# Kernel optimization log

Hardware: AMD Instinct MI355X
Metric: run time of the kernel (lower is better)

The kernel has to match this reference:

```python
import math
import jax, jax.numpy as jnp
from jax import lax

D_MODEL = 2048
BATCH = 4
SEQ = 2048
DEPTH = 2
DEC_BATCH = 128
DEC_SEQ = 4

N_MIXERS = 2
N_CONV_LAYERS = (DEPTH + 1) // 2
N_SSM_LAYERS = DEPTH // 2
N_META = 16
D_CONV = D_MODEL
CONV_WIDTH = 3
SSM_GROUP_WIDTH = 16
SSM_GROUPS = D_MODEL // SSM_GROUP_WIDTH
SSM_STATE = 64
D_FF = 4 * D_MODEL
NORM_EPS = 1e-6


def rmsnorm(x, g):
    x32 = x.astype(jnp.float32)
    y = x32 * lax.rsqrt(jnp.mean(x32 * x32, axis=-1, keepdims=True) + NORM_EPS)
    return (y * g.astype(jnp.float32)).astype(x.dtype)


def short_conv_mixer(u, conv_past, w_in, w_conv, w_out):
    L = u.shape[1]
    proj = u @ w_in
    b_gate, c_gate, h = jnp.split(proj, 3, axis=-1)
    v = (c_gate * h).astype(conv_past.dtype)
    vp = jnp.concatenate([conv_past, v], axis=1)
    conv = (w_conv[0] * vp[:, 0:L] + w_conv[1] * vp[:, 1:L + 1]
            + w_conv[2] * vp[:, 2:L + 2])
    out = (b_gate * conv) @ w_out
    new_past = vp[:, L:]
    return out.astype(u.dtype), new_past


def _scan_combine(e1, e2):
    a1r, a1i, b1r, b1i = e1
    a2r, a2i, b2r, b2i = e2
    ar = a2r * a1r - a2i * a1i
    ai = a2r * a1i + a2i * a1r
    br = a2r * b1r - a2i * b1i + b2r
    bi = a2r * b1i + a2i * b1r + b2i
    return (ar, ai, br, bi)


def s5_mixer(u, h0_re, h0_im, lam_re, lam_im, log_step, b_re, b_im, c_re, c_im, d_skip, w_a, w_b):
    bsz, L, _ = u.shape
    u32 = u.astype(jnp.float32).reshape(bsz, L, SSM_GROUPS, SSM_GROUP_WIDTH)
    dt = jnp.exp(log_step.astype(jnp.float32))[:, None]
    lr = lam_re.astype(jnp.float32)
    li = lam_im.astype(jnp.float32)
    mag = jnp.exp(lr * dt)
    abar_re = mag * jnp.cos(li * dt)
    abar_im = mag * jnp.sin(li * dt)
    nr = abar_re - 1.0
    ni = abar_im
    den = lr * lr + li * li
    q_re = (nr * lr + ni * li) / den
    q_im = (ni * lr - nr * li) / den
    br32 = b_re.astype(jnp.float32)
    bi32 = b_im.astype(jnp.float32)
    bbar_re = q_re[..., None] * br32 - q_im[..., None] * bi32
    bbar_im = q_re[..., None] * bi32 + q_im[..., None] * br32
    bu_re = jnp.einsum('btgc,gpc->btgp', u32, bbar_re)
    bu_im = jnp.einsum('btgc,gpc->btgp', u32, bbar_im)
    a_re = jnp.broadcast_to(abar_re, (1, L, SSM_GROUPS, SSM_STATE))
    a_im = jnp.broadcast_to(abar_im, (1, L, SSM_GROUPS, SSM_STATE))
    cum_ar, cum_ai, cum_br, cum_bi = lax.associative_scan(
        _scan_combine, (a_re, a_im, bu_re, bu_im), axis=1)
    h0r = h0_re.astype(jnp.float32)[:, None]
    h0i = h0_im.astype(jnp.float32)[:, None]
    h_re = cum_ar * h0r - cum_ai * h0i + cum_br
    h_im = cum_ar * h0i + cum_ai * h0r + cum_bi
    y = (jnp.einsum('gcp,btgp->btgc', c_re.astype(jnp.float32), h_re)
         - jnp.einsum('gcp,btgp->btgc', c_im.astype(jnp.float32), h_im)
         + d_skip.astype(jnp.float32).reshape(SSM_GROUPS, SSM_GROUP_WIDTH) * u32)
    y = y.reshape(bsz, L, D_MODEL)
    g = jax.nn.gelu(y)
    out = (g @ w_a.astype(jnp.float32)) * jax.nn.sigmoid(g @ w_b.astype(jnp.float32))
    return out.astype(u.dtype), h_re[:, -1].astype(h0_re.dtype), h_im[:, -1].astype(h0_im.dtype)


def sq_relu_mlp(x, w_up, w_down):
    h = jax.nn.relu(x @ w_up)
    return (h * h) @ w_down


def trunk(h, conv_past, ssm_re0, ssm_im0, norm_mixer, norm_mlp, norm_final,
          conv_w_in, conv_w, conv_w_out,
          ssm_lambda_re, ssm_lambda_im, ssm_log_step, ssm_b_re, ssm_b_im,
          ssm_c_re, ssm_c_im, ssm_d, ssm_glu_w_a, ssm_glu_w_b,
          mlp_w_up, mlp_w_down):
    new_conv, new_re, new_im = [], [], []
    for i in range(DEPTH):
        j = i // N_MIXERS
        hn = rmsnorm(h, norm_mixer[i])
        if i % N_MIXERS == 0:
            m, st = short_conv_mixer(hn, conv_past[j], conv_w_in[j], conv_w[j], conv_w_out[j])
            new_conv.append(st)
        else:
            m, sr, si = s5_mixer(hn, ssm_re0[j], ssm_im0[j], ssm_lambda_re[j], ssm_lambda_im[j],
                                 ssm_log_step[j], ssm_b_re[j], ssm_b_im[j], ssm_c_re[j], ssm_c_im[j],
                                 ssm_d[j], ssm_glu_w_a[j], ssm_glu_w_b[j])
            new_re.append(sr)
            new_im.append(si)
        h = h + m
        h = h + sq_relu_mlp(rmsnorm(h, norm_mlp[i]), mlp_w_up[i], mlp_w_down[i])
    h = rmsnorm(h, norm_final)
    return h, jnp.stack(new_conv), jnp.stack(new_re), jnp.stack(new_im)


def setup_inputs(seed: int = 0) -> dict:
    key = jax.random.key(seed)
    ks = jax.random.split(key, 32)
    f32 = jnp.float32
    nrm = lambda k, s, sc: (jax.random.normal(k, s, f32) * sc)
    x_prompt = nrm(ks[0], (BATCH, SEQ, D_MODEL), 1.0)
    x_sample = nrm(ks[1], (DEC_BATCH, DEC_SEQ, D_MODEL), 1.0)
    state_conv = nrm(ks[2], (N_CONV_LAYERS, DEC_BATCH, CONV_WIDTH - 1, D_CONV), 1.0)
    state_ssm_re = nrm(ks[3], (N_SSM_LAYERS, DEC_BATCH, SSM_GROUPS, SSM_STATE), 0.3)
    state_ssm_im = nrm(ks[4], (N_SSM_LAYERS, DEC_BATCH, SSM_GROUPS, SSM_STATE), 0.3)
    meta_tokens = nrm(ks[5], (N_META, D_MODEL), 1.0)
    norm_mixer = 1.0 + nrm(ks[6], (DEPTH, D_MODEL), 0.02)
    norm_mlp = 1.0 + nrm(ks[7], (DEPTH, D_MODEL), 0.02)
    norm_final = 1.0 + nrm(ks[8], (D_MODEL,), 0.02)
    conv_w_in = nrm(ks[9], (N_CONV_LAYERS, D_MODEL, 3 * D_CONV), D_MODEL ** -0.5)
    conv_w = nrm(ks[10], (N_CONV_LAYERS, CONV_WIDTH, D_CONV), CONV_WIDTH ** -0.5)
    conv_w_out = nrm(ks[11], (N_CONV_LAYERS, D_CONV, D_MODEL), D_CONV ** -0.5)
    n_idx = jnp.arange(SSM_STATE, dtype=f32)
    ssm_lambda_re = -0.5 + nrm(ks[12], (N_SSM_LAYERS, SSM_GROUPS, SSM_STATE), 0.01)
    ssm_lambda_im = math.pi * n_idx + nrm(ks[13], (N_SSM_LAYERS, SSM_GROUPS, SSM_STATE), 0.01)
    ssm_log_step = jax.random.uniform(ks[14], (N_SSM_LAYERS, SSM_GROUPS), f32,
                                      minval=math.log(1e-3), maxval=math.log(1e-1))
    bsc = (2.0 * SSM_GROUP_WIDTH) ** -0.5
    ssm_b_re = nrm(ks[15], (N_SSM_LAYERS, SSM_GROUPS, SSM_STATE, SSM_GROUP_WIDTH), bsc)
    ssm_b_im = nrm(ks[16], (N_SSM_LAYERS, SSM_GROUPS, SSM_STATE, SSM_GROUP_WIDTH), bsc)
    csc = 0.5
    ssm_c_re = nrm(ks[17], (N_SSM_LAYERS, SSM_GROUPS, SSM_GROUP_WIDTH, SSM_STATE), csc)
    ssm_c_im = nrm(ks[18], (N_SSM_LAYERS, SSM_GROUPS, SSM_GROUP_WIDTH, SSM_STATE), csc)
    ssm_d = nrm(ks[19], (N_SSM_LAYERS, D_MODEL), 1.0)
    ssm_glu_w_a = nrm(ks[20], (N_SSM_LAYERS, D_MODEL, D_MODEL), D_MODEL ** -0.5)
    ssm_glu_w_b = nrm(ks[21], (N_SSM_LAYERS, D_MODEL, D_MODEL), D_MODEL ** -0.5)
    mlp_w_up = nrm(ks[22], (DEPTH, D_MODEL, D_FF), D_MODEL ** -0.5)
    mlp_w_down = nrm(ks[23], (DEPTH, D_FF, D_MODEL), D_FF ** -0.5)
    return {
        "x_prompt": x_prompt, "x_sample": x_sample,
        "state_conv": state_conv, "state_ssm_re": state_ssm_re, "state_ssm_im": state_ssm_im,
        "meta_tokens": meta_tokens,
        "norm_mixer": norm_mixer, "norm_mlp": norm_mlp, "norm_final": norm_final,
        "conv_w_in": conv_w_in, "conv_w": conv_w, "conv_w_out": conv_w_out,
        "ssm_lambda_re": ssm_lambda_re, "ssm_lambda_im": ssm_lambda_im, "ssm_log_step": ssm_log_step,
        "ssm_b_re": ssm_b_re, "ssm_b_im": ssm_b_im, "ssm_c_re": ssm_c_re, "ssm_c_im": ssm_c_im,
        "ssm_d": ssm_d, "ssm_glu_w_a": ssm_glu_w_a, "ssm_glu_w_b": ssm_glu_w_b,
        "mlp_w_up": mlp_w_up, "mlp_w_down": mlp_w_down,
    }


def reference(x_prompt, x_sample, state_conv, state_ssm_re, state_ssm_im, meta_tokens,
              norm_mixer, norm_mlp, norm_final, conv_w_in, conv_w, conv_w_out,
              ssm_lambda_re, ssm_lambda_im, ssm_log_step, ssm_b_re, ssm_b_im,
              ssm_c_re, ssm_c_im, ssm_d, ssm_glu_w_a, ssm_glu_w_b, mlp_w_up, mlp_w_down):
    bp = x_prompt.shape[0]
    meta = jnp.broadcast_to(meta_tokens.astype(x_prompt.dtype)[None], (bp, N_META, D_MODEL))
    hp = jnp.concatenate([meta, x_prompt], axis=1)
    conv0 = jnp.zeros((N_CONV_LAYERS, bp, CONV_WIDTH - 1, D_CONV), state_conv.dtype)
    ssm0_re = jnp.zeros((N_SSM_LAYERS, bp, SSM_GROUPS, SSM_STATE), state_ssm_re.dtype)
    ssm0_im = jnp.zeros((N_SSM_LAYERS, bp, SSM_GROUPS, SSM_STATE), state_ssm_im.dtype)
    yp, conv_p, re_p, im_p = trunk(hp, conv0, ssm0_re, ssm0_im, norm_mixer, norm_mlp, norm_final,
                                   conv_w_in, conv_w, conv_w_out,
                                   ssm_lambda_re, ssm_lambda_im, ssm_log_step, ssm_b_re, ssm_b_im,
                                   ssm_c_re, ssm_c_im, ssm_d, ssm_glu_w_a, ssm_glu_w_b,
                                   mlp_w_up, mlp_w_down)
    y_prompt = yp[:, N_META:]
    y_sample, conv_s, re_s, im_s = trunk(x_sample, state_conv, state_ssm_re, state_ssm_im,
                                         norm_mixer, norm_mlp, norm_final,
                                         conv_w_in, conv_w, conv_w_out,
                                         ssm_lambda_re, ssm_lambda_im, ssm_log_step, ssm_b_re, ssm_b_im,
                                         ssm_c_re, ssm_c_im, ssm_d, ssm_glu_w_a, ssm_glu_w_b,
                                         mlp_w_up, mlp_w_down)
    return (y_prompt, y_sample, conv_p, re_p, im_p, conv_s, re_s, im_s)
```

## Files before the change

### kernel.hip

```cpp
#include <hip/hip_runtime.h>
#include <hip/hip_cooperative_groups.h>
#include <cstdio>
namespace cg = cooperative_groups;

#ifndef PHMASK
#define PHMASK 2047
#endif
#ifndef DBG_LAUNCH_MASK
#define DBG_LAUNCH_MASK 0x1FFF
#endif
#ifndef DBL_PHASE
#define DBL_PHASE -1
#define DBL_REPS 0
#endif
#ifndef N_LAUNCH_MODE
#define N_LAUNCH_MODE 1
#endif

#define LAS __attribute__((address_space(3)))
typedef unsigned short bf16_t;
typedef short bf16x8 __attribute__((ext_vector_type(8)));
typedef float f32x4 __attribute__((ext_vector_type(4)));
typedef float f32x2 __attribute__((ext_vector_type(2)));
typedef float f32x16 __attribute__((ext_vector_type(16)));
// ... 135 lines not shown
            PG8_LDA(At, 1, 1); PG8_STAGE(PG8_SA(1, 0), a3, voffA);
            PG8_BAR; PG8_WAIT_L(0); PG8_MMA(1, 0, At, B0); PG8_BAR; PG8_SCHED;
            PG8_STAGE(PG8_SB(1, 1), b3 + hstep, voffB);
            PG8_WAIT_V(6); PG8_BAR; PG8_MMA(1, 1, At, B1); PG8_BAR;
        }
        E(acc, cur, wr, wc, fr, fq);
        if (!has_next) break;
#pragma unroll
        for (int a = 0; a < 2; ++a)
#pragma unroll
            for (int b = 0; b < 2; ++b)
#pragma unroll
                for (int m = 0; m < 4; ++m)
#pragma unroll
                    for (int n = 0; n < 2; ++n) acc[a][b][m][n] = (f32x4){0.f, 0.f, 0.f, 0.f};
        cur = nxt; cA = nA; cB = nB; ++ui; nt = (cur.ks < 0 ? K : KS) / BK;
    }
    PG8_WAIT_V(0);
    if (wr == 0) PG8_BAR;
    PG8_BAR;
#undef PG8_SA
#undef PG8_SB
#undef PG8_STAGE
#undef PG8_LDA
#undef PG8_LDB
#undef PG8_MMA
#undef PG8_WAIT_V
#undef PG8_WAIT_L
#undef PG8_BAR
#undef PG8_SCHED
}
}

__device__ __forceinline__ u32x4 pack8(const f32x4 a, const f32x4 b) { u32x4 w; w.x = pk2(a[0], a[1]); w.y = pk2(a[2], a[3]); w.z = pk2(b[0], b[1]); w.w = pk2(b[2], b[3]); return w; }

struct EpiG1 {
    bf16_t* V; bf16_t* BG;
    __device__ __forceinline__ void operator()(const f32x4 (&acc)[2][2][4][2], const pg8::Unit& u, int wr, int wc, int fr, int fq) const {
        const int row0 = u.pm * 256 + wr * 64 + fr;
        if (u.pn < 16) {
            const int ch0 = 128 * u.pn + 32 * wc + 8 * fq;
#pragma unroll
            for (int ai = 0; ai < 2; ++ai)
#pragma unroll
                for (int m = 0; m < 4; ++m) { const size_t r = row0 + ai * 128 + m * 16;
                    *(u32x4*)(V + r * D + ch0) = pack8(acc[ai][0][m][0] * acc[ai][1][m][0], acc[ai][0][m][1] * acc[ai][1][m][1]); }
        } else {
            const int c0 = 256 * (u.pn - 16) + 32 * wc + 8 * fq;
#pragma unroll
            for (int ai = 0; ai < 2; ++ai)
#pragma unroll
                for (int m = 0; m < 4; ++m) { const size_t r = row0 + ai * 128 + m * 16;
#pragma unroll
                    for (int bj = 0; bj < 2; ++bj) *(u32x4*)(BG + r * D + c0 + 128 * bj) = pack8(acc[ai][bj][m][0], acc[ai][bj][m][1]); }
        }
    }
};
__device__ __forceinline__ const float* xsrc(KP kp, int row) {
    if (row < MPROMPT) { const int b = row / LP, pos = row - b * LP; return pos < 16 ? kp->in[5] + (size_t)pos * D : kp->in[0] + ((size_t)b * 2048 + (pos - 16)) * D; }
    if (row < MV) return kp->in[1] + (size_t)(row - MPROMPT) * D;
    return kp->in[5];
}
template <bool WBF> struct EpiRes {
    float* H; float* part; bf16_t* O; KP kp;
    __device__ __forceinline__ void operator()(const f32x4 (&acc)[2][2][4][2], const pg8::Unit& u, int wr, int wc, int fr, int fq) const {
        const int row0 = u.pm * 256 + wr * 64 + fr, c0 = 256 * u.pn + 32 * wc + 8 * fq;
#pragma unroll
        for (int ai = 0; ai < 2; ++ai) {
            f32x4 rv[4][2][2];
#pragma unroll
            for (int m = 0; m < 4; ++m) { const size_t r = row0 + ai * 128 + m * 16;
                const float* rp = WBF ? xsrc(kp, (int)r) + c0 : H + r * D + c0;
#pragma unroll
                for (int bj = 0; bj < 2; ++bj) { rv[m][bj][0] = *(const f32x4*)(rp + 128 * bj); rv[m][bj][1] = *(const f32x4*)(rp + 128 * bj + 4); } }
#pragma unroll
            for (int m = 0; m < 4; ++m) { const size_t r = row0 + ai * 128 + m * 16;
#pragma unroll
                for (int bj = 0; bj < 2; ++bj) { float* hp = H + r * D + c0 + 128 * bj;
                    const f32x4 h0 = rv[m][bj][0] + acc[ai][bj][m][0], h1 = rv[m][bj][1] + acc[ai][bj][m][1];
                    *(f32x4*)hp = h0; *(f32x4*)(hp + 4) = h1;
                    float ss = (h0[0] * h0[0] + h0[1] * h0[1]) + (h0[2] * h0[2] + h0[3] * h0[3]) + (h1[0] * h1[0] + h1[1] * h1[1]) + (h1[2] * h1[2] + h1[3] * h1[3]);
                    ss += __shfl_xor(ss, 16); ss += __shfl_xor(ss, 32);
                    if (fq == 0) part[r * 64 + 8 * u.pn + 4 * bj + wc] = ss;
                    if (WBF) *(u32x4*)(O + r * D + c0 + 128 * bj) = pack8(h0, h1); } }
            asm volatile("" ::: "memory"); }
    }
};
struct EpiUp {
    const LAS float* rstab; bf16_t* O;
    __device__ __forceinline__ void operator()(const f32x4 (&acc)[2][2][4][2], const pg8::Unit& u, int wr, int wc, int fr, int fq) const {
        const int row0 = u.pm * 256 + wr * 64 + fr, c0 = 256 * u.pn + 32 * wc + 8 * fq;
        const LAS float* rt = rstab + u.slot * 256 + wr * 64 + fr;
#pragma unroll
        for (int ai = 0; ai < 2; ++ai) {
#pragma unroll
            for (int m = 0; m < 4; ++m) { const size_t r = row0 + ai * 128 + m * 16; const float rs = rt[ai * 128 + m * 16];
#pragma unroll
                for (int bj = 0; bj < 2; ++bj) { f32x4 a0 = acc[ai][bj][m][0] * rs, a1 = acc[ai][bj][m][1] * rs;
#pragma unroll
                    for (int e = 0; e < 4; ++e) { a0[e] = fmaxf(a0[e], 0.f); a0[e] *= a0[e]; a1[e] = fmaxf(a1[e], 0.f); a1[e] *= a1[e]; }
                    *(u32x4*)(O + r * FF + c0 + 128 * bj) = pack8(a0, a1); } } }
    }
};
struct EpiGlu {
    float* H; float* part; bf16_t* O;
    __device__ __forceinline__ void operator()(const f32x4 (&acc)[2][2][4][2], const pg8::Unit& u, int wr, int wc, int fr, int fq) const {
        const int row0 = u.pm * 256 + wr * 64 + fr, ch0 = 128 * u.pn + 32 * wc + 8 * fq;
#pragma unroll
        for (int ai = 0; ai < 2; ++ai) {
            f32x4 rv[4][2];
#pragma unroll
            for (int m = 0; m < 4; ++m) { const float* hp = H + (size_t)(row0 + ai * 128 + m * 16) * D + ch0; rv[m][0] = *(const f32x4*)hp; rv[m][1] = *(const f32x4*)(hp + 4); }
#pragma unroll
            for (int m = 0; m < 4; ++m) { const size_t r = row0 + ai * 128 + m * 16;
                float* hp = H + r * D + ch0;
                f32x4 h0 = rv[m][0], h1 = rv[m][1];
#pragma unroll
                for (int e = 0; e < 4; ++e) { h0[e] += acc[ai][0][m][0][e] * __builtin_amdgcn_rcpf(1.0f + __expf(-acc[ai][1][m][0][e])); h1[e] += acc[ai][0][m][1][e] * __builtin_amdgcn_rcpf(1.0f + __expf(-acc[ai][1][m][1][e])); }
                *(f32x4*)hp = h0; *(f32x4*)(hp + 4) = h1;
                float ss = (h0[0] * h0[0] + h0[1] * h0[1]) + (h0[2] * h0[2] + h0[3] * h0[3]) + (h1[0] * h1[0] + h1[1] * h1[1]) + (h1[2] * h1[2] + h1[3] * h1[3]);
                ss += __shfl_xor(ss, 16); ss += __shfl_xor(ss, 32);
                if (fq == 0) part[r * 64 + 4 * u.pn + wc] = ss;
                *(u32x4*)(O + r * D + ch0) = pack8(h0, h1); }
            asm volatile("" ::: "memory"); }
    }
};

__device__ __forceinline__ void job_info(KP P_, int j, const float*& src, int& Nsrc, const float*& gain, bf16_t*& dst, int& K, int& k0, int& n0) {
    int mode, ndt; const float* src2 = nullptr; unsigned char* ws = P_->ws;
    if (j < 6144) { src = P_->in[9]; Nsrc = 6144; gain = P_->in[6]; dst = (bf16_t*)(ws + O_WIN); K = 2048; ndt = 96; mode = 1; }
    else if (j < 8192) { j -= 6144; src = P_->in[11]; Nsrc = 2048; gain = nullptr; dst = (bf16_t*)(ws + O_WOUT); K = 2048; ndt = 32; mode = 0; }
    else if (j < 16384) { j -= 8192; src = P_->in[22]; Nsrc = 8192; gain = P_->in[7]; dst = (bf16_t*)(ws + O_WUP0); K = 2048; ndt = 128; mode = 0; }
    else if (j < 24576) { j -= 16384; src = P_->in[23]; Nsrc = 2048; gain = nullptr; dst = (bf16_t*)(ws + O_WDN0); K = 8192; ndt = 32; mode = 0; }
    else if (j < 28672) { j -= 24576; src = P_->in[20]; src2 = P_->in[21]; Nsrc = 2048; gain = nullptr; dst = (bf16_t*)(ws + O_WGLU); K = 2048; ndt = 64; mode = 2; }
    else if (j < 36864) { j -= 28672; src = P_->in[22] + (size_t)2048 * 8192; Nsrc = 8192; gain = P_->in[7] + 2048; dst = (bf16_t*)(ws + O_WUP1); K = 2048; ndt = 128; mode = 0; }
    else { j -= 36864; src = P_->in[23] + (size_t)8192 * 2048; Nsrc = 2048; gain = nullptr; dst = (bf16_t*)(ws + O_WDN1); K = 8192; ndt = 32; mode = 0; }
    const int nb = j % ndt, kc = j / ndt; k0 = kc * 32; n0 = nb * 64;
    int col = n0;
    if (mode == 1) { if (n0 < 4096) { const int pn = n0 >> 8, bj = (n0 >> 7) & 1, j0 = n0 & 127; col = (bj ? 4096 : 2048) + 128 * pn + j0; } else col = n0 - 4096; }
    if (mode == 2) { const int pn = n0 >> 8, bj = (n0 >> 7) & 1, j0 = n0 & 127; col = 128 * pn + j0; if (bj) src = src2; }
    src += col;
}
constexpr int NJOBS = 45056, NJOBS_L0 = 24576, NJOBS_F1 = 31744, NJOBS_F2 = 38912;
__device__ __forceinline__ void convert_jobs(KP kp, int j0, int j1, int widx, int nw, int lane) {
    for (int j = j0 + widx; j < j1; j += nw) {
        const float* src; int Nsrc; const float* gain; bf16_t* dst; int K, k0, n0;
        job_info(kp, j, src, Nsrc, gain, dst, K, k0, n0);
        const float* sp = src + (size_t)k0 * Nsrc + lane;
        float v[32];
#pragma unroll
        for (int i = 0; i < 32; ++i) v[i] = sp[(size_t)i * Nsrc];
        if (gain) {
#pragma unroll
            for (int i = 0; i < 32; ++i) v[i] *= gain[k0 + i]; }
        bf16_t* dp = dst + (size_t)(n0 + lane) * K + k0;
#pragma unroll
// ... 88 lines not shown
            for (int e = 0; e < 8; ++e) { vm2[e] = st[e]; vm1[e] = st[D + e]; sm2[e] = st[2 * D + e]; sm1[e] = st[3 * D + e]; } }
        else if (pos0 == 0) {
#pragma unroll
            for (int e = 0; e < 8; ++e) { vm2[e] = 0.f; vm1[e] = 0.f; sm2[e] = 0.f; sm1[e] = 0.f; } }
        else { unpack8(*(const u32x4*)(V + (size_t)(row0 - 2) * D + ch), vm2); unpack8(*(const u32x4*)(V + (size_t)(row0 - 1) * D + ch), vm1);
#pragma unroll
            for (int e = 0; e < 8; ++e) { sm2[e] = 0.f; sm1[e] = 0.f; } }
#pragma unroll
        for (int r = 0; r < 8; ++r) {
            if (r == 4 && smp) {
                float* o = P.out + OUT_CONVS + (size_t)seq0 * 2 * D + ch;
                *(f32x4*)o = (f32x4){vm2[0], vm2[1], vm2[2], vm2[3]}; *(f32x4*)(o + 4) = (f32x4){vm2[4], vm2[5], vm2[6], vm2[7]};
                *(f32x4*)(o + D) = (f32x4){vm1[0], vm1[1], vm1[2], vm1[3]}; *(f32x4*)(o + D + 4) = (f32x4){vm1[4], vm1[5], vm1[6], vm1[7]};
#pragma unroll
                for (int e = 0; e < 8; ++e) { vm2[e] = sm2[e]; vm1[e] = sm1[e]; } }
            float v[8], bg[8]; unpack8(vq[r], v); unpack8(bq[r], bg);
            f32x4 o0, o1;
#pragma unroll
            for (int e = 0; e < 4; ++e) { o0[e] = bg[e] * (w0[e] * vm2[e] + w1[e] * vm1[e] + w2[e] * v[e]); o1[e] = bg[e + 4] * (w0[e + 4] * vm2[e + 4] + w1[e + 4] * vm1[e + 4] + w2[e + 4] * v[e + 4]); }
            *(u32x4*)(BG + (size_t)(row0 + r) * D + ch) = pack8(o0, o1);
#pragma unroll
            for (int e = 0; e < 8; ++e) { vm2[e] = vm1[e]; vm1[e] = v[e]; } }
        if (smp || pos0 + 8 == LP) { float* o = smp ? P.out + OUT_CONVS + (size_t)(seq0 + 1) * 2 * D + ch : P.out + OUT_CONVP + (size_t)b * 2 * D + ch;
            *(f32x4*)o = (f32x4){vm2[0], vm2[1], vm2[2], vm2[3]}; *(f32x4*)(o + 4) = (f32x4){vm2[4], vm2[5], vm2[6], vm2[7]};
            *(f32x4*)(o + D) = (f32x4){vm1[0], vm1[1], vm1[2], vm1[3]}; *(f32x4*)(o + D + 4) = (f32x4){vm1[4], vm1[5], vm1[6], vm1[7]}; }
    }
}

constexpr int S5_CUT = 44;
constexpr int S5_PITCH = 68, S5_UP = 20, S5_RSQ_BYTES = 2112 * 4, S5_WLDS = 32 * S5_PITCH * 4 + 32 * S5_UP * 4 + 128;
template <int MODE>
__device__ __forceinline__ void s5_job(const Params& P, LAS unsigned char* lds, LAS unsigned char* wl, int lane, int g, int idx, int ck0, int ck1, float& hr, float& hi) {
    constexpr bool SAMPLE = (MODE == 1), LIGHT = (MODE == 2);
    const float* Hb = (const float*)(P.ws + O_H); const float* part = (const float*)(P.ws + O_PART); bf16_t* GA = (bf16_t*)(P.ws + O_ABF);
    const int t32 = lane & 31, hlf = lane >> 5, t16 = lane & 15, q = lane >> 4;
    const f32x2 ab = ((const f32x2*)(P.ws + O_ABAR))[g * 64 + lane]; const float ar = ab[0], ai = ab[1];
    bf16x8 Bf[4], Cf[4];
#pragma unroll
    for (int i = 0; i < 4; ++i) { Bf[i] = ((const bf16x8*)(P.ws + O_BFR))[(g * 4 + i) * 64 + lane]; if (!LIGHT) Cf[i] = ((const bf16x8*)(P.ws + O_CFR))[(g * 4 + i) * 64 + lane]; }
    const float* gn = P.in[6] + D;
    const f32x4 gnA0 = *(const f32x4*)(gn + 16 * g + 8 * hlf), gnA1 = *(const f32x4*)(gn + 16 * g + 8 * hlf + 4);
    const f32x4 z4 = (f32x4){0.f, 0.f, 0.f, 0.f};
    const f32x4 dE = LIGHT ? z4 : *(const f32x4*)(P.in[19] + 16 * g + 4 * q);
    const LAS float* rsq = (const LAS float*)lds;
    LAS unsigned* Hp = (LAS unsigned*)wl; LAS float* U = (LAS float*)(wl + 32 * S5_PITCH * 4);
    float c15r = 0.f, c15i = 0.f;
    const int rowbase = SAMPLE ? MPROMPT + 32 * idx : idx * LP;
    f32x4 x0 = z4, x1 = z4;
    { const size_t row = rowbase + 32 * ck0 + t32; x0 = *(const f32x4*)(Hb + row * D + 16 * g + 8 * hlf); x1 = *(const f32x4*)(Hb + row * D + 16 * g + 8 * hlf + 4); }
    for (int ck = ck0; ck < ck1; ++ck) {
        const int row0 = rowbase + 32 * ck, nvalid = SAMPLE ? 32 : (LP - 32 * ck < 32 ? LP - 32 * ck : 32);
        float rs;
        if (SAMPLE) { const size_t row = row0 + t32; float ss = 0.f; const f32x4* pp = (const f32x4*)(part + row * 64 + 32 * hlf);
#pragma unroll
            for (int i = 0; i < 8; ++i) { const f32x4 v = pp[i]; ss += (v[0] + v[1]) + (v[2] + v[3]); }
            ss += __shfl_xor(ss, 32); rs = rsqrtf(ss * (1.0f / D) + EPS); }
        else rs = rsq[32 * ck + t32];
        f32x4 u0 = x0 * rs * gnA0, u1 = x1 * rs * gnA1;
        if (!SAMPLE && t32 >= nvalid) { u0 = z4; u1 = z4; }
        if (SAMPLE && hlf == 0) U[t32 * S5_UP + 16] = rs;
        union { u32x4 u; bf16x8 b; } af; af.u = pack8(u0, u1);
        if (!SAMPLE && ck + 1 < ck1) {
            const size_t row = row0 + 32 + t32; x0 = *(const f32x4*)(Hb + row * D + 16 * g + 8 * hlf); x1 = *(const f32x4*)(Hb + row * D + 16 * g + 8 * hlf + 4); }
        const f32x16 z16 = {0.f, 0.f, 0.f, 0.f, 0.f, 0.f, 0.f, 0.f, 0.f, 0.f, 0.f, 0.f, 0.f, 0.f, 0.f, 0.f};
        f32x16 R0 = __builtin_amdgcn_mfma_f32_32x32x16_bf16(af.b, Bf[0], z16, 0, 0, 0);
        f32x16 R1 = __builtin_amdgcn_mfma_f32_32x32x16_bf16(af.b, Bf[1], z16, 0, 0, 0);
        f32x16 I0 = __builtin_amdgcn_mfma_f32_32x32x16_bf16(af.b, Bf[2], z16, 0, 0, 0);
        f32x16 I1 = __builtin_amdgcn_mfma_f32_32x32x16_bf16(af.b, Bf[3], z16, 0, 0, 0);
#pragma unroll
        for (int i = 0; i < 16; ++i) {
            auto sr = __builtin_amdgcn_permlane32_swap(__float_as_uint(R0[i]), __float_as_uint(R1[i]), false, false); R0[i] = __uint_as_float(sr[0]); R1[i] = __uint_as_float(sr[1]);
            auto si = __builtin_amdgcn_permlane32_swap(__float_as_uint(I0[i]), __float_as_uint(I1[i]), false, false); I0[i] = __uint_as_float(si[0]); I1[i] = __uint_as_float(si[1]); }
        float h0r[8], h0i[8];
        if (SAMPLE) {
#pragma unroll
            for (int s = 0; s < 8; ++s) { const size_t o = ((size_t)(8 * idx + s) * NG + g) * NST + lane; h0r[s] = P.in[3][o]; h0i[s] = P.in[4][o]; } }
#pragma unroll
        for (int t = 0; t < 32; ++t) {
            const int i = 4 * (t >> 3) + (t & 3); const bool up = (t >> 2) & 1;
            const float bre = up ? R1[i] : R0[i], bim = up ? I1[i] : I0[i];
            if (SAMPLE && (t & 3) == 0) { hr = h0r[t >> 2]; hi = h0i[t >> 2]; }
            const float nr = fmaf(ar, hr, fmaf(-ai, hi, bre)), ni = fmaf(ar, hi, fmaf(ai, hr, bim));
            hr = nr; hi = ni;
            if (!LIGHT) Hp[t * S5_PITCH + lane] = pk2(nr, ni);
            if (MODE == 0 && t == 15) { c15r = nr; c15i = ni; }
            if (SAMPLE && (t & 3) == 3) { const size_t o = ((size_t)(8 * idx + (t >> 2)) * NG + g) * NST + lane; P.out[OUT_RES + o] = nr; P.out[OUT_IMS + o] = ni; }
        }
        if (!LIGHT) {
        asm volatile("s_waitcnt lgkmcnt(0)" ::: "memory");
#pragma unroll
        for (int tb = 0; tb < 2; ++tb) {
            f32x4 y = z4;
#pragma unroll
            for (int kk = 0; kk < 4; ++kk) { const bf16x8 hf = *(const LAS bf16x8*)(Hp + (16 * tb + t16) * S5_PITCH + 16 * kk + 4 * q);
                y = __builtin_amdgcn_mfma_f32_16x16x32_bf16(Cf[kk], hf, y, 0, 0, 0); }
            const int t = 16 * tb + t16;
            if (t < nvalid) { const size_t r2 = row0 + t; const float rs2 = SAMPLE ? U[t * S5_UP + 16] : rsq[32 * ck + t];
                const f32x4 uu = *(const f32x4*)(Hb + r2 * D + 16 * g + 4 * q) * rs2 * *(const f32x4*)(gn + 16 * g + 4 * q);
                f32x4 o;
#pragma unroll
                for (int e = 0; e < 4; ++e) { const float yy = y[e] + dE[e] * uu[e];
                    const float z = 1.5957691216057308f * (yy + 0.044715f * yy * yy * yy); o[e] = yy * __builtin_amdgcn_rcpf(1.0f + __expf(-z)); }
                u32x2 w; w.x = pk2(o[0], o[1]); w.y = pk2(o[2], o[3]);
                *(u32x2*)(GA + r2 * D + 16 * g + 4 * q) = w; }
        }
        asm volatile("s_waitcnt lgkmcnt(0)" ::: "memory");
        }
    }
    if (MODE == 0 && ck1 == 65) { const size_t o = ((size_t)idx * NG + g) * NST + lane; P.out[OUT_REP + o] = c15r; P.out[OUT_IMP + o] = c15i; }
}
__device__ __forceinline__ void s5_phase(KP kp, LAS unsigned char* lds, int bid, int G) {
    const Params P = *launder(kp); bid = opaque_s(bid); G = opaque_s(G);
    const int tid = opaque_v(threadIdx.x), lane = tid & 63, wave = __builtin_amdgcn_readfirstlane(tid >> 6);
    LAS unsigned char* wl = lds + S5_RSQ_BYTES + wave * S5_WLDS;
    const float* part = (const float*)(P.ws + O_PART);
    bool first = true;
    for (int pb = bid; pb < 256 || first; pb += G) {
        const int b = pb >> 6, sg = (pb >> 5) & 1, ck0 = sg ? S5_CUT : 0, ck1 = sg ? 65 : S5_CUT;
        if (pb < 256) {
            LAS float* rsq = (LAS float*)lds; const int rend = 32 * ck1 < LP ? 32 * ck1 : LP;
            for (int r = tid; r < rend; r += NTHREADS) { const f32x4* pp = (const f32x4*)(part + (size_t)(b * LP + r) * 64); float ss = 0.f;
#pragma unroll
                for (int i = 0; i < 16; ++i) { const f32x4 v = pp[i]; ss += (v[0] + v[1]) + (v[2] + v[3]); }
                rsq[r] = rsqrtf(ss * (1.0f / D) + EPS); }
        }
        __syncthreads();
        if (wave < 4) { if (pb < 256) { const int g = 4 * (pb & 31) + wave; float hr = 0.f, hi = 0.f;
            if (ck0 > 0) s5_job<2>(P, lds, wl, lane, g, b, 0, ck0, hr, hi);
            s5_job<0>(P, lds, wl, lane, g, b, ck0, ck1, hr, hi); } }
        if (wave < 4 && first) { for (int sj = bid * 4 + wave; sj < 16 * NG; sj += 4 * G) { float hr = 0.f, hi = 0.f; s5_job<1>(P, lds, wl, lane, sj % NG, sj / NG, 0, 1, hr, hi); } }
        first = false;
        __syncthreads();
    }
}


__device__ __forceinline__ float* slot_ptr(unsigned char* ws, int slot) { return (float*)(ws + (slot < 128 ? O_WIN + (size_t)slot * 262144 : O_ABF + (size_t)(slot - 128) * 262144)); }
__device__ __forceinline__ void final_phase(KP kp, int bid, int G) {
    const Params P = *launder(kp); bid = opaque_s(bid); G = opaque_s(G);
    const int tid = opaque_v(threadIdx.x), lane = tid & 63, wave = __builtin_amdgcn_readfirstlane(tid >> 6);
    const float* H = (const float*)(P.ws + O_H); const float* gf = P.in[8];
    pg8::StaticOrder SO; SO.init(MP, 2048, G, 0, SPLIT_DN);
    const bool split = !(SO.nwg % G == 0 || (long)(SO.nwg % G) * SPLIT_DN > G);
    const int ntail = split ? SO.nwg - SO.nfull : 0;
    for (int row = wave * G + bid; row < MV; row += 8 * G) {
        float* o;
        if (row < MPROMPT) { const int b = row / LP, pos = row % LP; if (pos < 16) continue; o = P.out + OUT_YP + ((size_t)b * 2048 + (pos - 16)) * D; }
        else o = P.out + OUT_YS + (size_t)(row - MPROMPT) * D;
        f32x4 v[8];
#pragma unroll
        for (int j = 0; j < 8; ++j) v[j] = *(const f32x4*)(H + (size_t)row * D + 4 * lane + 256 * j);
        const int pm = row >> 8, rl = row & 255;
        for (int tu = 0; tu < ntail; ++tu) { pg8::Unit u; SO.map(SO.nfull + tu, u);
            if (u.pm == pm) { f32x4 a = (f32x4){0.f, 0.f, 0.f, 0.f};
                for (int s2 = 0; s2 < SPLIT_DN; ++s2) a += *(const f32x4*)(slot_ptr(P.ws, tu * SPLIT_DN + s2) + (size_t)rl * 256 + 4 * lane);
#pragma unroll
                for (int j = 0; j < 8; ++j) if (j == u.pn) v[j] += a; } }
        float ss = 0.f;
#pragma unroll
        for (int j = 0; j < 8; ++j) ss += (v[j][0] * v[j][0] + v[j][1] * v[j][1]) + (v[j][2] * v[j][2] + v[j][3] * v[j][3]);
#pragma unroll
        for (int of = 1; of < 64; of <<= 1) ss += __shfl_xor(ss, of);
        const float rs = rsqrtf(ss * (1.0f / D) + EPS);
#pragma unroll
        for (int j = 0; j < 8; ++j) { const f32x4 gg = *(const f32x4*)(gf + 4 * lane + 256 * j); *(f32x4*)(o + 4 * lane + 256 * j) = v[j] * rs * gg; }
    }
}
struct EpiAll {
    int mode; float* H; float* part; bf16_t* O; bf16_t* O2; unsigned char* ws; KP kp; const LAS float* rstab;
    __device__ __forceinline__ void operator()(const f32x4 (&acc)[2][2][4][2], const pg8::Unit& u, int wr, int wc, int fr, int fq) const {
        if (u.ks >= 0) {
            float* Pp = slot_ptr(ws, u.slot) + (size_t)(wr * 64 + fr) * 256 + 32 * wc + 8 * fq;
#pragma unroll
            for (int ai = 0; ai < 2; ++ai)
#pragma unroll
                for (int m = 0; m < 4; ++m)
#pragma unroll
                    for (int bj = 0; bj < 2; ++bj) { float* p = Pp + (size_t)(ai * 128 + m * 16) * 256 + 128 * bj; *(f32x4*)p = acc[ai][bj][m][0]; *(f32x4*)(p + 4) = acc[ai][bj][m][1]; }
        }
        else if (mode == 0) { EpiG1 e{O, O2}; e(acc, u, wr, wc, fr, fq); }
        else if (mode == 1) { EpiRes<true> e{H, part, O, kp}; e(acc, u, wr, wc, fr, fq); }
        else if (mode == 2) { EpiUp e{rstab, O}; e(acc, u, wr, wc, fr, fq); }
        else if (mode == 3) { EpiRes<false> e{H, part, nullptr, kp}; e(acc, u, wr, wc, fr, fq); }
        else { EpiGlu e{H, part, O}; e(acc, u, wr, wc, fr, fq); }
    }
};
__device__ __forceinline__ void reduce_phase(KP kp, int bid, int G, int S, bool wbf) {
    const Params P = *launder(kp); bid = opaque_s(bid); G = opaque_s(G);
    const int tid = opaque_v(threadIdx.x), lane = tid & 63, wave = tid >> 6;
    float* H = (float*)(P.ws + O_H); float* part = (float*)(P.ws + O_PART); bf16_t* A = (bf16_t*)(P.ws + O_ABF);
    pg8::StaticOrder SO; SO.init(MP, 2048, G, 0, S);
    if (SO.nwg % G == 0 || (long)(SO.nwg % G) * S > G) return;
    const int ntail = SO.nwg - SO.nfull;
    constexpr int RB = 3;
    for (int w0 = wave * G + bid; w0 < ntail * 256; w0 += RB * 8 * G) {
        f32x4 a[RB], res[RB]; int tuv[RB], rv[RB], pmv[RB], pnv[RB];
#pragma unroll
        for (int k = 0; k < RB; ++k) { const int w = w0 + k * 8 * G; const bool ok = w < ntail * 256; const int ww = ok ? w : w0;
            tuv[k] = ww >> 8; rv[k] = ww & 255; pg8::Unit u; SO.map(SO.nfull + tuv[k], u); pmv[k] = u.pm; pnv[k] = ok ? u.pn : -1;
            a[k] = (f32x4){0.f, 0.f, 0.f, 0.f};
            for (int s2 = 0; s2 < S; ++s2) a[k] += *(const f32x4*)(slot_ptr(P.ws, tuv[k] * S + s2) + (size_t)rv[k] * 256 + 4 * lane);
            const size_t off = (size_t)(pmv[k] * 256 + rv[k]) * D + u.pn * 256 + 4 * lane;
            res[k] = wbf ? *(const f32x4*)(xsrc(kp, pmv[k] * 256 + rv[k]) + u.pn * 256 + 4 * lane) : *(const f32x4*)(H + off); }
#pragma unroll
        for (int k = 0; k < RB; ++k) { if (pnv[k] < 0) continue;
            const size_t row = (size_t)(pmv[k] * 256 + rv[k]);
            const f32x4 h = res[k] + a[k]; *(f32x4*)(H + row * D + pnv[k] * 256 + 4 * lane) = h;
            float ss = (h[0] * h[0] + h[1] * h[1]) + (h[2] * h[2] + h[3] * h[3]);
            ss += __shfl_xor(ss, 1); ss += __shfl_xor(ss, 2); ss += __shfl_xor(ss, 4);
            if ((lane & 7) == 0) part[row * 64 + 8 * pnv[k] + (lane >> 3)] = ss;
            if (wbf) { u32x2 o; o.x = pk2(h[0], h[1]); o.y = pk2(h[2], h[3]); *(u32x2*)(A + row * D + pnv[k] * 256 + 4 * lane) = o; } }
    }
}

#define XB_TMO      128
#define XB_XCNT(j)  (256  + 64 * (j))
#define XB_XSUB(j)  (1280 + 64 * (j))
#define XB_XGEN(j)  (2304 + 64 * (j))
#define XB_TOP      3328
#define XB_TOPGEN   3392
#define XCD_BAR_WORDS 3456
#define XB_SPIN_CAP (1u << 18)
__device__ __forceinline__ unsigned xb_ld(unsigned* p)              { return __hip_atomic_load(p, __ATOMIC_RELAXED, __HIP_MEMORY_SCOPE_AGENT); }
__device__ __forceinline__ unsigned xb_add(unsigned* p, unsigned v) { return __hip_atomic_fetch_add(p, v, __ATOMIC_RELAXED, __HIP_MEMORY_SCOPE_AGENT); }
__device__ __forceinline__ unsigned xb_xcc_id() { return (unsigned)__builtin_amdgcn_s_getreg((3 << 11) | 20) & 0xFu; }
#define XB_SPIN(cond, bar) do { unsigned _sp = 0; while (cond) { __builtin_amdgcn_s_sleep(1); \
    if ((++_sp & 255u) == 0u) { if (xb_ld(&(bar)[XB_TMO])) break; if (_sp > XB_SPIN_CAP) { atomicAdd(&(bar)[XB_TMO], 1u); break; } } } } while (0)
__device__ __forceinline__ void xcd_barrier_complete(unsigned* bar, unsigned x, unsigned G, unsigned& nloc, unsigned& nx) {
    unsigned sum, cnt, mine, sp = 0u;
    for (;;) {
        sum = 0u; cnt = 0u; mine = 0u;
#pragma unroll
        for (unsigned j = 0; j < 16; ++j) { const unsigned c = xb_ld(&bar[XB_XCNT(j)]); sum += c; cnt += (c > 0u) ? 1u : 0u; mine = (j == x) ? c : mine; }
        if (sum == G) break;
        __builtin_amdgcn_s_sleep(1);
        if ((++sp & 255u) == 0u) { if (xb_ld(&bar[XB_TMO])) break; if (sp > XB_SPIN_CAP) { atomicAdd(&bar[XB_TMO], 1u); break; } }
    }
    nloc = mine > 0u ? mine : 1u; nx = cnt > 0u ? cnt : 1u;
}
__device__ __forceinline__ void xcd_barrier(unsigned* bar, volatile LAS unsigned* st) {
    asm volatile("s_waitcnt vmcnt(0)" ::: "memory");
    __syncthreads();
    if (threadIdx.x == 0) {
        __builtin_amdgcn_s_waitcnt(0);
// ... 11 lines not shown
            else XB_SPIN(xb_ld(&bar[XB_TOPGEN]) == tg, bar);
            __builtin_amdgcn_fence(__ATOMIC_ACQUIRE, "agent");
            xb_add(&bar[XB_XGEN(x)], 1u);
            asm volatile("s_waitcnt vmcnt(0)" ::: "memory");
        } else {
            XB_SPIN(xb_ld(&bar[XB_XGEN(x)]) == gen, bar);
            __builtin_amdgcn_fence(__ATOMIC_ACQUIRE, "agent");
            asm volatile("s_waitcnt vmcnt(0)" ::: "memory");
        }
    }
    __syncthreads();
}

__global__ void __launch_bounds__(NTHREADS, 2) fwd_kernel(Params Parg) {
    extern __shared__ __attribute__((aligned(16))) unsigned char shm[];
    LAS unsigned char* lds = (LAS unsigned char*)shm;
    const int bid = blockIdx.x, G = gridDim.x;
    KP kp = (KP)__builtin_amdgcn_kernarg_segment_ptr();
    const int ph_lo = kp->ph_lo, ph_hi = kp->ph_hi;
    volatile LAS unsigned* xst = (volatile LAS unsigned*)(lds + pg8::STAGE_BYTES);
    if (threadIdx.x == 0) { xst[0] = 0u; xst[1] = 0u; (void)xb_add((unsigned*)(kp->ws + O_BAR) + XB_XCNT(xb_xcc_id()), 1u); }
    __syncthreads();
    for (int ph = ph_lo; ph < ph_hi; ++ph) {
        if (ph == 0) prep_phase(kp, lds, bid, G);
        else if (ph == 2) conv_phase(kp, bid, G);
        else if (ph == 8) s5_phase(kp, lds, bid, G);
        else if (ph == 12) final_phase(kp, bid, G);
        else if (ph == 4) reduce_phase(kp, bid, G, SPLIT_G2, true);
        else if (ph == 7) reduce_phase(kp, bid, G, SPLIT_DN, false);
        else {
            size_t oa, ob, oo, oo2 = 0; int N, K, mode, S = 1;
            if (ph == 1) { oa = O_ABF; ob = O_WIN; N = 6144; K = 2048; mode = 0; oo = O_V; oo2 = O_BG; }
            else if (ph == 3) { oa = O_BG; ob = O_WOUT; N = 2048; K = 2048; mode = 1; oo = O_ABF; S = SPLIT_G2; }
            else if (ph == 5) { oa = O_ABF; ob = O_WUP0; N = 8192; K = 2048; mode = 2; oo = O_ACT; }
            else if (ph == 6) { oa = O_ACT; ob = O_WDN0; N = 2048; K = 8192; mode = 3; oo = 0; S = SPLIT_DN; }
            else if (ph == 9) { oa = O_ABF; ob = O_WGLU; N = 4096; K = 2048; mode = 4; oo = O_ABF2; }
            else if (ph == 10) { oa = O_ABF2; ob = O_WUP1; N = 8192; K = 2048; mode = 2; oo = O_ACT; }
            else { oa = O_ACT; ob = O_WDN1; N = 2048; K = 8192; mode = 3; oo = 0; S = SPLIT_DN; }
            unsigned char* ws = launder(kp)->ws;
            if ((N / 256) * (MP / 256) % G == 0 || (long)((N / 256) * (MP / 256) % G) * S > G) S = 1;
            pg8::Gemm g{(const bf16_t*)(ws + oa), (const bf16_t*)(ws + ob), MP, N, K}; pg8::StaticOrder S_; S_.init(MP, N, G, bid, S);
            LAS float* rstab = (LAS float*)(lds + pg8::STAGE_BYTES + 16);
            if (mode == 2) {
                const int t = opaque_v(threadIdx.x), row = t >> 1, hf = t & 1; const float* part = (const float*)(ws + O_PART);
                pg8::Unit u;
                for (int i = 0; i < RS_UNITS && S_.next(i, u); ++i) { const f32x4* pp = (const f32x4*)(part + (size_t)(u.pm * 256 + row) * 64 + 32 * hf); float ss = 0.f;
#pragma unroll
                    for (int k = 0; k < 8; ++k) { const f32x4 v = pp[k]; ss += (v[0] + v[1]) + (v[2] + v[3]); }
                    ss += __shfl_xor(ss, 1);
                    if (hf == 0) rstab[i * 256 + row] = rsqrtf(ss * (1.0f / D) + EPS); }
                __syncthreads();
            }
            EpiAll E{mode, (float*)(ws + O_H), (float*)(ws + O_PART), (bf16_t*)(ws + oo), (bf16_t*)(ws + oo2), ws, kp, rstab};
            pg8::gemm_phase(lds, g, S_, E);
            if (ph == 1 || ph == 5 || ph == 9 || ph == 10) { const int r = ((N / 256) * (MP / 256)) % G;
                const int j0 = ph == 1 ? 6144 : (ph == 5 ? 16384 : (ph == 9 ? 28672 : 36864)), j1 = ph == 1 ? 16384 : (ph == 5 ? 28672 : (ph == 9 ? 36864 : 45056));
                if (r == 0) filler_phase(kp, bid, G, 0, j0, j1); else if (bid >= r) filler_phase(kp, bid, G, r, j0, j1); }
        }
        if (ph + 1 < ph_hi) {
            if (ph_hi > 1000) { __syncthreads(); cg::this_grid().sync(); }
            else xcd_barrier((unsigned*)(launder(kp)->ws + O_BAR), xst);
        }
    }
}

constexpr int LDS_BYTES = pg8::STAGE_BYTES + 16 + RS_UNITS * 256 * 4;
extern "C" void kernel_launch(void* const* d_in, const int* in_sizes, int n_in, void* d_out, int out_size, void* d_ws, size_t ws_size, hipStream_t stream) {
    static int grid = 0;
    if (grid == 0) {
        if (n_in != 24 || ws_size < O_END) { fprintf(stderr, "kernel_launch: unexpected n_in %d or ws_size %zu (< %zu)\n", n_in, ws_size, (size_t)O_END); grid = -1; return; }
        int dev = 0, cus = 0, per_cu = 0;
        hipGetDevice(&dev); hipDeviceGetAttribute(&cus, hipDeviceAttributeMultiprocessorCount, dev);
        hipFuncSetAttribute((const void*)fwd_kernel, hipFuncAttributeMaxDynamicSharedMemorySize, LDS_BYTES);
        hipOccupancyMaxActiveBlocksPerMultiprocessor(&per_cu, (const void*)fwd_kernel, NTHREADS, LDS_BYTES);
        if (per_cu < 1) per_cu = 1;
        (void)hipGetLastError();
        grid = cus * 1;
        (void)per_cu;
    }
    if (grid < 0) return;
    if (hipMemsetAsync((char*)d_ws + O_BAR, 0, 16384, stream) != hipSuccess) return;
    Params p{};
    for (int i = 0; i < 24; ++i) p.in[i] = (const float*)d_in[i];
    p.out = (float*)d_out; p.ws = (unsigned char*)d_ws;
#if N_LAUNCH_MODE == 1
    p.ph_lo = 0; p.ph_hi = NPHASES;
// ... 8 lines not shown
```

Baseline: 1.847 ms.

## Store residual stream in bf16 and feed it directly to MLP up-projection

The fp32 residual buffer H becomes a bf16 buffer. The separate bf16 copy that each residual epilogue and reduce pass wrote for the next GEMM is dropped, and the MLP up-projection phases now read H directly as their A operand. This halves residual read/write traffic and removes one extra store stream in the residual, GLU and reduce epilogues, plus the S5 and final-norm loads. In exchange the residual accumulates in bf16 across layers, which loses precision and may move results closer to the tolerance.

```diff
diff --git a/kernel.hip b/kernel.hip
--- a/kernel.hip
+++ b/kernel.hip
@@ -191,6 +191,9 @@
 }
 }
 
+__device__ __forceinline__ f32x4 up4lo(const u32x4 w) { return (f32x4){bf_lo(w.x), bf_hi(w.x), bf_lo(w.y), bf_hi(w.y)}; }
+__device__ __forceinline__ f32x4 up4hi(const u32x4 w) { return (f32x4){bf_lo(w.z), bf_hi(w.z), bf_lo(w.w), bf_hi(w.w)}; }
+__device__ __forceinline__ f32x4 up4(const u32x2 w) { return (f32x4){bf_lo(w.x), bf_hi(w.x), bf_lo(w.y), bf_hi(w.y)}; }
 __device__ __forceinline__ u32x4 pack8(const f32x4 a, const f32x4 b) { u32x4 w; w.x = pk2(a[0], a[1]); w.y = pk2(a[2], a[3]); w.z = pk2(b[0], b[1]); w.w = pk2(b[2], b[3]); return w; }
 
 struct EpiG1 {
@@ -221,7 +224,7 @@
     return kp->in[5];
 }
 template <bool WBF> struct EpiRes {
-    float* H; float* part; bf16_t* O; KP kp;
+    bf16_t* HB; float* part; bf16_t* O; KP kp;
     __device__ __forceinline__ void operator()(const f32x4 (&acc)[2][2][4][2], const pg8::Unit& u, int wr, int wc, int fr, int fq) const {
         const int row0 = u.pm * 256 + wr * 64 + fr, c0 = 256 * u.pn + 32 * wc + 8 * fq;
 #pragma unroll
@@ -229,19 +232,21 @@
             f32x4 rv[4][2][2];
 #pragma unroll
             for (int m = 0; m < 4; ++m) { const size_t r = row0 + ai * 128 + m * 16;
-                const float* rp = WBF ? xsrc(kp, (int)r) + c0 : H + r * D + c0;
-#pragma unroll
-                for (int bj = 0; bj < 2; ++bj) { rv[m][bj][0] = *(const f32x4*)(rp + 128 * bj); rv[m][bj][1] = *(const f32x4*)(rp + 128 * bj + 4); } }
+                if (WBF) { const float* rp = xsrc(kp, (int)r) + c0;
+#pragma unroll
+                    for (int bj = 0; bj < 2; ++bj) { rv[m][bj][0] = *(const f32x4*)(rp + 128 * bj); rv[m][bj][1] = *(const f32x4*)(rp + 128 * bj + 4); } }
+                else {
+#pragma unroll
+                    for (int bj = 0; bj < 2; ++bj) { const u32x4 w = *(const u32x4*)(HB + r * D + c0 + 128 * bj); rv[m][bj][0] = up4lo(w); rv[m][bj][1] = up4hi(w); } } }
 #pragma unroll
             for (int m = 0; m < 4; ++m) { const size_t r = row0 + ai * 128 + m * 16;
 #pragma unroll
-                for (int bj = 0; bj < 2; ++bj) { float* hp = H + r * D + c0 + 128 * bj;
+                for (int bj = 0; bj < 2; ++bj) {
                     const f32x4 h0 = rv[m][bj][0] + acc[ai][bj][m][0], h1 = rv[m][bj][1] + acc[ai][bj][m][1];
-                    *(f32x4*)hp = h0; *(f32x4*)(hp + 4) = h1;
+                    *(u32x4*)(HB + r * D + c0 + 128 * bj) = pack8(h0, h1);
                     float ss = (h0[0] * h0[0] + h0[1] * h0[1]) + (h0[2] * h0[2] + h0[3] * h0[3]) + (h1[0] * h1[0] + h1[1] * h1[1]) + (h1[2] * h1[2] + h1[3] * h1[3]);
                     ss += __shfl_xor(ss, 16); ss += __shfl_xor(ss, 32);
-                    if (fq == 0) part[r * 64 + 8 * u.pn + 4 * bj + wc] = ss;
-                    if (WBF) *(u32x4*)(O + r * D + c0 + 128 * bj) = pack8(h0, h1); } }
+                    if (fq == 0) part[r * 64 + 8 * u.pn + 4 * bj + wc] = ss; } }
             asm volatile("" ::: "memory"); }
     }
 };
@@ -262,25 +267,23 @@
     }
 };
 struct EpiGlu {
-    float* H; float* part; bf16_t* O;
+    bf16_t* HB; float* part; bf16_t* O;
     __device__ __forceinline__ void operator()(const f32x4 (&acc)[2][2][4][2], const pg8::Unit& u, int wr, int wc, int fr, int fq) const {
         const int row0 = u.pm * 256 + wr * 64 + fr, ch0 = 128 * u.pn + 32 * wc + 8 * fq;
 #pragma unroll
         for (int ai = 0; ai < 2; ++ai) {
-            f32x4 rv[4][2];
-#pragma unroll
-            for (int m = 0; m < 4; ++m) { const float* hp = H + (size_t)(row0 + ai * 128 + m * 16) * D + ch0; rv[m][0] = *(const f32x4*)hp; rv[m][1] = *(const f32x4*)(hp + 4); }
+            u32x4 rv[4];
+#pragma unroll
+            for (int m = 0; m < 4; ++m) rv[m] = *(const u32x4*)(HB + (size_t)(row0 + ai * 128 + m * 16) * D + ch0);
 #pragma unroll
             for (int m = 0; m < 4; ++m) { const size_t r = row0 + ai * 128 + m * 16;
-                float* hp = H + r * D + ch0;
-                f32x4 h0 = rv[m][0], h1 = rv[m][1];
+                f32x4 h0 = up4lo(rv[m]), h1 = up4hi(rv[m]);
 #pragma unroll
                 for (int e = 0; e < 4; ++e) { h0[e] += acc[ai][0][m][0][e] * __builtin_amdgcn_rcpf(1.0f + __expf(-acc[ai][1][m][0][e])); h1[e] += acc[ai][0][m][1][e] * __builtin_amdgcn_rcpf(1.0f + __expf(-acc[ai][1][m][1][e])); }
-                *(f32x4*)hp = h0; *(f32x4*)(hp + 4) = h1;
+                *(u32x4*)(HB + r * D + ch0) = pack8(h0, h1);
                 float ss = (h0[0] * h0[0] + h0[1] * h0[1]) + (h0[2] * h0[2] + h0[3] * h0[3]) + (h1[0] * h1[0] + h1[1] * h1[1]) + (h1[2] * h1[2] + h1[3] * h1[3]);
                 ss += __shfl_xor(ss, 16); ss += __shfl_xor(ss, 32);
-                if (fq == 0) part[r * 64 + 4 * u.pn + wc] = ss;
-                *(u32x4*)(O + r * D + ch0) = pack8(h0, h1); }
+                if (fq == 0) part[r * 64 + 4 * u.pn + wc] = ss; }
             asm volatile("" ::: "memory"); }
     }
 };
@@ -435,7 +438,7 @@
 template <int MODE>
 __device__ __forceinline__ void s5_job(const Params& P, LAS unsigned char* lds, LAS unsigned char* wl, int lane, int g, int idx, int ck0, int ck1, float& hr, float& hi) {
     constexpr bool SAMPLE = (MODE == 1), LIGHT = (MODE == 2);
-    const float* Hb = (const float*)(P.ws + O_H); const float* part = (const float*)(P.ws + O_PART); bf16_t* GA = (bf16_t*)(P.ws + O_ABF);
+    const bf16_t* Hb = (const bf16_t*)(P.ws + O_H); const float* part = (const float*)(P.ws + O_PART); bf16_t* GA = (bf16_t*)(P.ws + O_ABF);
     const int t32 = lane & 31, hlf = lane >> 5, t16 = lane & 15, q = lane >> 4;
     const f32x2 ab = ((const f32x2*)(P.ws + O_ABAR))[g * 64 + lane]; const float ar = ab[0], ai = ab[1];
     bf16x8 Bf[4], Cf[4];
@@ -450,7 +453,7 @@
     float c15r = 0.f, c15i = 0.f;
     const int rowbase = SAMPLE ? MPROMPT + 32 * idx : idx * LP;
     f32x4 x0 = z4, x1 = z4;
-    { const size_t row = rowbase + 32 * ck0 + t32; x0 = *(const f32x4*)(Hb + row * D + 16 * g + 8 * hlf); x1 = *(const f32x4*)(Hb + row * D + 16 * g + 8 * hlf + 4); }
+    { const size_t row = rowbase + 32 * ck0 + t32; const u32x4 w = *(const u32x4*)(Hb + row * D + 16 * g + 8 * hlf); x0 = up4lo(w); x1 = up4hi(w); }
     for (int ck = ck0; ck < ck1; ++ck) {
         const int row0 = rowbase + 32 * ck, nvalid = SAMPLE ? 32 : (LP - 32 * ck < 32 ? LP - 32 * ck : 32);
         float rs;
@@ -464,7 +467,7 @@
         if (SAMPLE && hlf == 0) U[t32 * S5_UP + 16] = rs;
         union { u32x4 u; bf16x8 b; } af; af.u = pack8(u0, u1);
         if (!SAMPLE && ck + 1 < ck1) {
-            const size_t row = row0 + 32 + t32; x0 = *(const f32x4*)(Hb + row * D + 16 * g + 8 * hlf); x1 = *(const f32x4*)(Hb + row * D + 16 * g + 8 * hlf + 4); }
+            const size_t row = row0 + 32 + t32; const u32x4 w = *(const u32x4*)(Hb + row * D + 16 * g + 8 * hlf); x0 = up4lo(w); x1 = up4hi(w); }
         const f32x16 z16 = {0.f, 0.f, 0.f, 0.f, 0.f, 0.f, 0.f, 0.f, 0.f, 0.f, 0.f, 0.f, 0.f, 0.f, 0.f, 0.f};
         f32x16 R0 = __builtin_amdgcn_mfma_f32_32x32x16_bf16(af.b, Bf[0], z16, 0, 0, 0);
         f32x16 R1 = __builtin_amdgcn_mfma_f32_32x32x16_bf16(af.b, Bf[1], z16, 0, 0, 0);
@@ -499,7 +502,7 @@
                 y = __builtin_amdgcn_mfma_f32_16x16x32_bf16(Cf[kk], hf, y, 0, 0, 0); }
             const int t = 16 * tb + t16;
             if (t < nvalid) { const size_t r2 = row0 + t; const float rs2 = SAMPLE ? U[t * S5_UP + 16] : rsq[32 * ck + t];
-                const f32x4 uu = *(const f32x4*)(Hb + r2 * D + 16 * g + 4 * q) * rs2 * *(const f32x4*)(gn + 16 * g + 4 * q);
+                const f32x4 uu = up4(*(const u32x2*)(Hb + r2 * D + 16 * g + 4 * q)) * rs2 * *(const f32x4*)(gn + 16 * g + 4 * q);
                 f32x4 o;
 #pragma unroll
                 for (int e = 0; e < 4; ++e) { const float yy = y[e] + dE[e] * uu[e];
@@ -542,7 +545,7 @@
 __device__ __forceinline__ void final_phase(KP kp, int bid, int G) {
     const Params P = *launder(kp); bid = opaque_s(bid); G = opaque_s(G);
     const int tid = opaque_v(threadIdx.x), lane = tid & 63, wave = __builtin_amdgcn_readfirstlane(tid >> 6);
-    const float* H = (const float*)(P.ws + O_H); const float* gf = P.in[8];
+    const bf16_t* H = (const bf16_t*)(P.ws + O_H); const float* gf = P.in[8];
     pg8::StaticOrder SO; SO.init(MP, 2048, G, 0, SPLIT_DN);
     const bool split = !(SO.nwg % G == 0 || (long)(SO.nwg % G) * SPLIT_DN > G);
     const int ntail = split ? SO.nwg - SO.nfull : 0;
@@ -552,7 +555,7 @@
         else o = P.out + OUT_YS + (size_t)(row - MPROMPT) * D;
         f32x4 v[8];
 #pragma unroll
-        for (int j = 0; j < 8; ++j) v[j] = *(const f32x4*)(H + (size_t)row * D + 4 * lane + 256 * j);
+        for (int j = 0; j < 8; ++j) v[j] = up4(*(const u32x2*)(H + (size_t)row * D + 4 * lane + 256 * j));
         const int pm = row >> 8, rl = row & 255;
         for (int tu = 0; tu < ntail; ++tu) { pg8::Unit u; SO.map(SO.nfull + tu, u);
             if (u.pm == pm) { f32x4 a = (f32x4){0.f, 0.f, 0.f, 0.f};
@@ -570,7 +573,7 @@
     }
 }
 struct EpiAll {
-    int mode; float* H; float* part; bf16_t* O; bf16_t* O2; unsigned char* ws; KP kp; const LAS float* rstab;
+    int mode; bf16_t* H; float* part; bf16_t* O; bf16_t* O2; unsigned char* ws; KP kp; const LAS float* rstab;
     __device__ __forceinline__ void operator()(const f32x4 (&acc)[2][2][4][2], const pg8::Unit& u, int wr, int wc, int fr, int fq) const {
         if (u.ks >= 0) {
             float* Pp = slot_ptr(ws, u.slot) + (size_t)(wr * 64 + fr) * 256 + 32 * wc + 8 * fq;
@@ -591,7 +594,7 @@
 __device__ __forceinline__ void reduce_phase(KP kp, int bid, int G, int S, bool wbf) {
     const Params P = *launder(kp); bid = opaque_s(bid); G = opaque_s(G);
     const int tid = opaque_v(threadIdx.x), lane = tid & 63, wave = tid >> 6;
-    float* H = (float*)(P.ws + O_H); float* part = (float*)(P.ws + O_PART); bf16_t* A = (bf16_t*)(P.ws + O_ABF);
+    bf16_t* H = (bf16_t*)(P.ws + O_H); float* part = (float*)(P.ws + O_PART);
     pg8::StaticOrder SO; SO.init(MP, 2048, G, 0, S);
     if (SO.nwg % G == 0 || (long)(SO.nwg % G) * S > G) return;
     const int ntail = SO.nwg - SO.nfull;
@@ -604,15 +607,15 @@
             a[k] = (f32x4){0.f, 0.f, 0.f, 0.f};
             for (int s2 = 0; s2 < S; ++s2) a[k] += *(const f32x4*)(slot_ptr(P.ws, tuv[k] * S + s2) + (size_t)rv[k] * 256 + 4 * lane);
             const size_t off = (size_t)(pmv[k] * 256 + rv[k]) * D + u.pn * 256 + 4 * lane;
-            res[k] = wbf ? *(const f32x4*)(xsrc(kp, pmv[k] * 256 + rv[k]) + u.pn * 256 + 4 * lane) : *(const f32x4*)(H + off); }
+            res[k] = wbf ? *(const f32x4*)(xsrc(kp, pmv[k] * 256 + rv[k]) + u.pn * 256 + 4 * lane) : up4(*(const u32x2*)(H + off)); }
 #pragma unroll
         for (int k = 0; k < RB; ++k) { if (pnv[k] < 0) continue;
             const size_t row = (size_t)(pmv[k] * 256 + rv[k]);
-            const f32x4 h = res[k] + a[k]; *(f32x4*)(H + row * D + pnv[k] * 256 + 4 * lane) = h;
+            const f32x4 h = res[k] + a[k]; { u32x2 o; o.x = pk2(h[0], h[1]); o.y = pk2(h[2], h[3]); *(u32x2*)(H + row * D + pnv[k] * 256 + 4 * lane) = o; }
             float ss = (h[0] * h[0] + h[1] * h[1]) + (h[2] * h[2] + h[3] * h[3]);
             ss += __shfl_xor(ss, 1); ss += __shfl_xor(ss, 2); ss += __shfl_xor(ss, 4);
             if ((lane & 7) == 0) part[row * 64 + 8 * pnv[k] + (lane >> 3)] = ss;
-            if (wbf) { u32x2 o; o.x = pk2(h[0], h[1]); o.y = pk2(h[2], h[3]); *(u32x2*)(A + row * D + pnv[k] * 256 + 4 * lane) = o; } }
+            }
     }
 }
 
@@ -690,10 +693,10 @@
             size_t oa, ob, oo, oo2 = 0; int N, K, mode, S = 1;
             if (ph == 1) { oa = O_ABF; ob = O_WIN; N = 6144; K = 2048; mode = 0; oo = O_V; oo2 = O_BG; }
             else if (ph == 3) { oa = O_BG; ob = O_WOUT; N = 2048; K = 2048; mode = 1; oo = O_ABF; S = SPLIT_G2; }
-            else if (ph == 5) { oa = O_ABF; ob = O_WUP0; N = 8192; K = 2048; mode = 2; oo = O_ACT; }
+            else if (ph == 5) { oa = O_H; ob = O_WUP0; N = 8192; K = 2048; mode = 2; oo = O_ACT; }
             else if (ph == 6) { oa = O_ACT; ob = O_WDN0; N = 2048; K = 8192; mode = 3; oo = 0; S = SPLIT_DN; }
             else if (ph == 9) { oa = O_ABF; ob = O_WGLU; N = 4096; K = 2048; mode = 4; oo = O_ABF2; }
-            else if (ph == 10) { oa = O_ABF2; ob = O_WUP1; N = 8192; K = 2048; mode = 2; oo = O_ACT; }
+            else if (ph == 10) { oa = O_H; ob = O_WUP1; N = 8192; K = 2048; mode = 2; oo = O_ACT; }
             else { oa = O_ACT; ob = O_WDN1; N = 2048; K = 8192; mode = 3; oo = 0; S = SPLIT_DN; }
             unsigned char* ws = launder(kp)->ws;
             if ((N / 256) * (MP / 256) % G == 0 || (long)((N / 256) * (MP / 256) % G) * S > G) S = 1;
@@ -709,7 +712,7 @@
                     if (hf == 0) rstab[i * 256 + row] = rsqrtf(ss * (1.0f / D) + EPS); }
                 __syncthreads();
             }
-            EpiAll E{mode, (float*)(ws + O_H), (float*)(ws + O_PART), (bf16_t*)(ws + oo), (bf16_t*)(ws + oo2), ws, kp, rstab};
+            EpiAll E{mode, (bf16_t*)(ws + O_H), (float*)(ws + O_PART), (bf16_t*)(ws + oo), (bf16_t*)(ws + oo2), ws, kp, rstab};
             pg8::gemm_phase(lds, g, S_, E);
             if (ph == 1 || ph == 5 || ph == 9 || ph == 10) { const int r = ((N / 256) * (MP / 256)) % G;
                 const int j0 = ph == 1 ? 6144 : (ph == 5 ? 16384 : (ph == 9 ? 28672 : 36864)), j1 = ph == 1 ? 16384 : (ph == 5 ? 28672 : (ph == 9 ? 36864 : 45056));
```

New measurement: 1.798 ms. -2.6%, faster.
